# Optimization experiments

Hardware: AMD Instinct MI355X
Metric: run time of the kernel (lower is better)

Reference implementation:

```python
"""One inference step (DEPTH=1 layer) of a hybrid decoder: parallel gated branches of
(A) gated linear attention (GLA, per-token causal recurrence evaluated chunkwise) and
(B) a causal multi-scale pooling mixer (PoolFormer style), merged by per-channel sigmoid
gates and one output projection, followed by a squared-ReLU MLP, with pre-RMSNorm,
plain residual adds and one final RMSNorm.

Inputs:
  x_prompt   (BATCH, SEQ, D_MODEL)          new sequences, positions 0..SEQ-1
  x_sample   (DEC_BATCH, DEC_SEQ, D_MODEL)  new tokens at positions PAST_LEN..PAST_LEN+DEC_SEQ-1
  state_gla  (DEC_BATCH, GLA_HEADS, GLA_DK, GLA_DV)  GLA recurrent state after PAST_LEN tokens
  state_pool (DEC_BATCH, POOL_BUF, POOL_WIDTH)       last POOL_BUF pooling-branch input rows
  weights (shared by both groups)
Returns the tuple
  (y_prompt   (BATCH, SEQ, D_MODEL),
   y_sample   (DEC_BATCH, DEC_SEQ, D_MODEL),
   new_state_gla_prompt  (BATCH, GLA_HEADS, GLA_DK, GLA_DV),
   new_state_pool_prompt (BATCH, POOL_BUF, POOL_WIDTH),
   new_state_gla_sample  (DEC_BATCH, GLA_HEADS, GLA_DK, GLA_DV),
   new_state_pool_sample (DEC_BATCH, POOL_BUF, POOL_WIDTH))
"""
import jax, jax.numpy as jnp
from jax import lax
import numpy as np

D_MODEL = 2048
BATCH = 4
SEQ = 2048
DEPTH = 1
DEC_BATCH = 128
DEC_SEQ = 8
PAST_LEN = 16384

GLA_HEADS = 4
GLA_DK = D_MODEL // 2 // GLA_HEADS
GLA_DV = D_MODEL // GLA_HEADS
GATE_RANK = 16
GATE_TAU = 16.0
GLA_CHUNK = 64
POOL_WIDTH = D_MODEL // 2
POOL_GROUPS = 4
POOL_GROUP_W = POOL_WIDTH // POOL_GROUPS
POOL_OUT_GROUP_W = D_MODEL // POOL_GROUPS
POOL_WINDOWS = (2, 4, 8, 16)
POOL_BUF = max(POOL_WINDOWS) - 1
D_FF = 4 * D_MODEL
EPS = 1e-6

Q_W = GLA_HEADS * GLA_DK
K_W = GLA_HEADS * GLA_DK
V_W = GLA_HEADS * GLA_DV
R_W = GLA_HEADS * GLA_DV
A_W = GATE_RANK
U_W = POOL_WIDTH
GA_W = D_MODEL
GB_W = D_MODEL
IN_W = Q_W + K_W + V_W + R_W + A_W + U_W + GA_W + GB_W
IN_SPLITS = tuple(int(s) for s in np.cumsum([Q_W, K_W, V_W, R_W, A_W, U_W, GA_W]))


def rmsnorm(x, g):
    xf = x.astype(jnp.float32)
    y = xf * lax.rsqrt(jnp.mean(xf * xf, axis=-1, keepdims=True) + EPS)
    return (y * g.astype(jnp.float32)).astype(x.dtype)


def gla_scan(q, k, v, log_a, s0):
    """Per-token GLA recurrence S_t = diag(a_t) S_{t-1} + k_t^T v_t, o_t = q_t S_t,
    evaluated over blocks of GLA_CHUNK positions (exact, causal within each block).
    q,k,log_a: (B,T,H,DK); v: (B,T,H,DV); s0: (B,H,DK,DV)."""
    B, T = q.shape[0], q.shape[1]
    c = min(GLA_CHUNK, T)
    n = -(-T // c)
    pad = n * c - T

    def blocks(t):
        t = jnp.pad(t.astype(jnp.float32), ((0, 0), (0, pad), (0, 0), (0, 0)))
        return t.reshape(B, n, c, GLA_HEADS, t.shape[-1]).transpose(1, 0, 3, 2, 4)

    mask = jnp.tril(jnp.ones((c, c), dtype=bool))

    def step(S, inp):
        qc, kc, vc, ac = inp
        b = jnp.cumsum(ac, axis=2)
        diff = b[:, :, :, None, :] - b[:, :, None, :, :]
        decay = jnp.exp(jnp.where(mask[:, :, None], diff, -jnp.inf))
        scores = jnp.einsum('bhtd,bhsd,bhtsd->bhts', qc, kc, decay)
        o = (jnp.einsum('bhts,bhsv->bhtv', scores, vc)
             + jnp.einsum('bhtd,bhdv->bhtv', qc * jnp.exp(b), S))
        b_last = b[:, :, -1:, :]
        S_new = (jnp.exp(b_last[:, :, 0, :])[..., None] * S
                 + jnp.einsum('bhsd,bhsv->bhdv', kc * jnp.exp(b_last - b), vc))
        return S_new, o

    S, o = lax.scan(step, s0.astype(jnp.float32),
                    (blocks(q), blocks(k), blocks(v), blocks(log_a)))
    o = o.transpose(1, 0, 3, 2, 4).reshape(B, n * c, GLA_HEADS, GLA_DV)[:, :T]
    return o, S


def multiscale_pool(u, buf, start_pos):
    """Causal trailing-window means (windows 2/4/8/16 on four channel groups) minus the
    token itself, via cumulative sums over [buf; u]. u: (B,T,C); buf: (B,POOL_BUF,C).
    Windows at the sequence start average over the available positions only."""
    T = u.shape[1]
    ext = jnp.concatenate([buf.astype(jnp.float32), u.astype(jnp.float32)], axis=1)
    csum = jnp.pad(jnp.cumsum(ext, axis=1), ((0, 0), (1, 0), (0, 0)))
    pos = start_pos + jnp.arange(T) + 1
    outs = []
    for g, w in enumerate(POOL_WINDOWS):
        lo, hi = g * POOL_GROUP_W, (g + 1) * POOL_GROUP_W
        s = (csum[:, POOL_BUF + 1:POOL_BUF + 1 + T, lo:hi]
             - csum[:, POOL_BUF + 1 - w:POOL_BUF + 1 - w + T, lo:hi])
        cnt = jnp.minimum(pos, w).astype(jnp.float32)[None, :, None]
        outs.append(s / cnt)
    pooled = jnp.concatenate(outs, axis=-1)
    return (pooled - u.astype(jnp.float32)).astype(u.dtype)


def layer(x, s_gla0, pool_buf, start_pos, norm_mix_g, w_in, w_alpha_up, b_alpha,
          gla_norm_g, pool_w, pool_scale, w_out, norm_mlp_g, w_up, w_down, norm_final_g):
    B, T, _ = x.shape
    h = rmsnorm(x, norm_mix_g)
    z = h @ w_in
    q, k, v, r, a_lr, u, ga, gb = jnp.split(z, IN_SPLITS, axis=-1)
    q = q.reshape(B, T, GLA_HEADS, GLA_DK) * (GLA_DK ** -0.5)
    k = k.reshape(B, T, GLA_HEADS, GLA_DK)
    v = v.reshape(B, T, GLA_HEADS, GLA_DV)
    a_logit = (a_lr @ w_alpha_up + b_alpha).astype(jnp.float32)
    log_a = (jax.nn.log_sigmoid(a_logit) / GATE_TAU).reshape(B, T, GLA_HEADS, GLA_DK)
    o, s_gla = gla_scan(q, k, v, log_a, s0=s_gla0)
    o = rmsnorm(o, gla_norm_g).reshape(B, T, V_W).astype(x.dtype)
    o_a = o * jax.nn.silu(r)
    p = multiscale_pool(u, pool_buf, start_pos)
    o_b = jnp.einsum('btgc,gcd->btgd', p.reshape(B, T, POOL_GROUPS, POOL_GROUP_W),
                     pool_w).reshape(B, T, D_MODEL) * pool_scale
    m = jax.nn.sigmoid(ga) * o_a + jax.nn.sigmoid(gb) * o_b
    x = x + m @ w_out
    h2 = rmsnorm(x, norm_mlp_g)
    x = x + jnp.square(jax.nn.relu(h2 @ w_up)) @ w_down
    y = rmsnorm(x, norm_final_g)
    new_buf = jnp.concatenate([pool_buf.astype(u.dtype), u], axis=1)[:, -POOL_BUF:]
    return y, s_gla, new_buf


def setup_inputs(seed: int = 0) -> dict:
    key = jax.random.key(seed)
    ks = jax.random.split(key, 16)
    f32 = jnp.float32
    nrm = lambda k, shape, scale: jax.random.normal(k, shape, f32) * scale
    return {
        "x_prompt": nrm(ks[0], (BATCH, SEQ, D_MODEL), 1.0),
        "x_sample": nrm(ks[1], (DEC_BATCH, DEC_SEQ, D_MODEL), 1.0),
        "state_gla": nrm(ks[2], (DEC_BATCH, GLA_HEADS, GLA_DK, GLA_DV), 1.0),
        "state_pool": nrm(ks[3], (DEC_BATCH, POOL_BUF, POOL_WIDTH), 1.0),
        "norm_mix_g": 1.0 + nrm(ks[4], (D_MODEL,), 0.02),
        "w_in": nrm(ks[5], (D_MODEL, IN_W), D_MODEL ** -0.5),
        "w_alpha_up": nrm(ks[6], (GATE_RANK, Q_W), GATE_RANK ** -0.5),
        "b_alpha": nrm(ks[7], (Q_W,), 0.1),
        "gla_norm_g": 1.0 + nrm(ks[8], (GLA_DV,), 0.02),
        "pool_w": nrm(ks[9], (POOL_GROUPS, POOL_GROUP_W, POOL_OUT_GROUP_W), POOL_GROUP_W ** -0.5),
        "pool_scale": 1.0 + nrm(ks[10], (D_MODEL,), 0.1),
        "w_out": nrm(ks[11], (D_MODEL, D_MODEL), D_MODEL ** -0.5),
        "norm_mlp_g": 1.0 + nrm(ks[12], (D_MODEL,), 0.02),
        "w_up": nrm(ks[13], (D_MODEL, D_FF), D_MODEL ** -0.5),
        "w_down": nrm(ks[14], (D_FF, D_MODEL), D_FF ** -0.5),
        "norm_final_g": 1.0 + nrm(ks[15], (D_MODEL,), 0.02),
    }


def reference(x_prompt, x_sample, state_gla, state_pool, norm_mix_g, w_in, w_alpha_up,
              b_alpha, gla_norm_g, pool_w, pool_scale, w_out, norm_mlp_g, w_up, w_down,
              norm_final_g):
    params = (norm_mix_g, w_in, w_alpha_up, b_alpha, gla_norm_g, pool_w, pool_scale,
              w_out, norm_mlp_g, w_up, w_down, norm_final_g)
    y_p, y_s = x_prompt, x_sample
    s_gla_p = jnp.zeros((BATCH, GLA_HEADS, GLA_DK, GLA_DV), jnp.float32)
    buf_p = jnp.zeros((BATCH, POOL_BUF, POOL_WIDTH), x_prompt.dtype)
    s_gla_s, buf_s = state_gla, state_pool
    for _ in range(DEPTH):
        y_p, s_gla_p, buf_p = layer(y_p, s_gla_p, buf_p, 0, *params)
        y_s, s_gla_s, buf_s = layer(y_s, s_gla_s, buf_s, PAST_LEN, *params)
    return (y_p, y_s, s_gla_p, buf_p, s_gla_s, buf_s)
```

## Files before the change

### kernel.hip

```cpp
#include <hip/hip_runtime.h>
#include <cstdio>
#include <cstdint>

#ifndef PHMASK
#define PHMASK 0x1ff
#endif
#ifndef PROBE_MASK
#define PROBE_MASK 0
#endif
#ifndef PROBE_VAR
#define PROBE_VAR 0
#endif
#ifndef MK_N_LAUNCHES
#define MK_N_LAUNCHES 1
#endif

#define GAS __attribute__((address_space(1)))
#define LAS __attribute__((address_space(3)))
typedef unsigned short bf16;
typedef unsigned v4u __attribute__((ext_vector_type(4)));
typedef unsigned v2u __attribute__((ext_vector_type(2)));
typedef float f32x4 __attribute__((ext_vector_type(4)));
typedef float f32x2 __attribute__((ext_vector_type(2)));
typedef short bf16x8 __attribute__((ext_vector_type(8)));
// ... 478 lines not shown
                    const f32x4 v[2][2] = {{acc[ai][0][m][0], acc[ai][0][m][1]}, {acc[ai][1][m][0], acc[ai][1][m][1]}}; epi2_comp(X, cur, v, sq[k], ai, m, wr, wc, fr_, fq_); }
            } else if (cur.st == 0) { float sq[8]; f32x4 nv[2][2], pv[2][2];
                { const int cc = cur.pn * 256 + wc * 32 + 8 * fq_;
#pragma unroll
                for (int bj = 0; bj < 2; ++bj) { nv[bj][0] = *(gptr4)(X.gn + ((cc + bj * 128) & 511)); nv[bj][1] = *(gptr4)(X.gn + ((cc + bj * 128) & 511) + 4); pv[bj][0] = *(gptr4)(X.pscale + cc + bj * 128); pv[bj][1] = *(gptr4)(X.pscale + cc + bj * 128 + 4); } }
#pragma unroll
                for (int k = 0; k < 8; ++k) sq[k] = ((const float*)(X.ctl + CW_SSQ))[(cur.pm * 256 + (k >> 2) * 128 + wr * 64 + (k & 3) * 16 + fr_) * 4 + (cur.pn >> 1)];
#pragma unroll
                for (int k = 0; k < 8; ++k) { const int ai = k >> 2, m = k & 3;
                    const f32x4 v[2][2] = {{acc[ai][0][m][0], acc[ai][0][m][1]}, {acc[ai][1][m][0], acc[ai][1][m][1]}}; epi0_comp(X, cur, v, sq[k], nv, pv, ai, m, wr, wc, fr_, fq_); }
            } else {
#pragma unroll
            for (int ai = 0; ai < 2; ++ai)
#pragma unroll
                for (int m = 0; m < 4; ++m) { const f32x4 v[2][2] = {{acc[ai][0][m][0], acc[ai][0][m][1]}, {acc[ai][1][m][0], acc[ai][1][m][1]}}; olds[ai * 4 + m] = epi_rg(X, cur, v, ai, m, wr, wc, fr_, fq_); }
            }
            if (cur.st < 3) {
                const int widx = (cur.st == 0 ? CW_CNTP : (cur.st == 1 ? CW_CNT5 : CW_CNT6)) + 64 * cur.pm;
                if (early) pend = widx;
                else { asm volatile("s_waitcnt vmcnt(0)" ::: "memory"); if (lane == 0) __hip_atomic_fetch_add(X.ctl + widx, 1u, __ATOMIC_RELAXED, __HIP_MEMORY_SCOPE_AGENT); } }
        } else {
            const __amdgpu_buffer_rsrc_t rsl = __builtin_amdgcn_make_buffer_rsrc((void*)(X.ws + WS_SLAB + (size_t)(cur.r * 8 + cur.s) * 131072), (short)0, 131072, 0x00020000);
#pragma unroll
            for (int ai = 0; ai < 2; ++ai)
#pragma unroll
                for (int bj = 0; bj < 2; ++bj)
#pragma unroll
                    for (int m = 0; m < 4; ++m) st16_wt(rsl, (unsigned)((((ai * 2 + bj) * 4 + m)) * 8192 + tid * 16), pk8(acc[ai][bj][m][0], acc[ai][bj][m][1]));
            asm volatile("s_waitcnt vmcnt(0)" ::: "memory");
            if (lane == 0) __hip_atomic_fetch_add(X.ctl + CW_CNTS + 64 * cur.r, 1u, __ATOMIC_RELAXED, __HIP_MEMORY_SCOPE_AGENT);
            wait_count(X.ctl + CW_CNTS + 64 * cur.r, 64u, X.ctl + CW_TMO);
            const int rai = cur.s >> 2, rm = cur.s & 3;
            f32x4 v[2][2] = {{(f32x4){0.f, 0.f, 0.f, 0.f}, (f32x4){0.f, 0.f, 0.f, 0.f}}, {(f32x4){0.f, 0.f, 0.f, 0.f}, (f32x4){0.f, 0.f, 0.f, 0.f}}};
            const char* sb = (const char*)(X.ws + WS_SLAB) + (size_t)cur.r * 8 * 131072 + (size_t)((rai * 2) * 4 + rm) * 8192 + (size_t)tid * 16;
#pragma unroll
            for (int p = 0; p < 8; ++p)
#pragma unroll
                for (int bj = 0; bj < 2; ++bj) { const v4u x = *(const v4u*)(sb + (size_t)p * 131072 + (size_t)(bj * 4) * 8192);
                    v[bj][0] += (f32x4){bf2f(x.x & 0xffffu), bf2f(x.x >> 16), bf2f(x.y & 0xffffu), bf2f(x.y >> 16)};
                    v[bj][1] += (f32x4){bf2f(x.z & 0xffffu), bf2f(x.z >> 16), bf2f(x.w & 0xffffu), bf2f(x.w >> 16)}; }
            if (G != 256) (void)epi_rg(X, cur, v, rai, rm, wr, wc, fr_, fq_);
            else {
                LAS float* XP = (LAS float*)(lds + STAGE_BYTES); LAS float* XR = XP + 1024;
                v4u xr4[2]; x1_load(X, cur, rai, rm, wr, wc, fr_, fq_, xr4); const float ss = x2_rg(v, xr4);
                if (fq_ == 0) XP[(wr * 16 + fr_) * 4 + wc] = ss;
                PG8_WAIT_L(0); PG8_BAR; asm volatile("" ::: "memory");
                const int gi = (cur.pm - 32) * 8 + cur.s; float* xs4 = (float*)(X.ws + WS_XS4) + (size_t)gi * 256;
                if (tid < 32) { const f32x4 p4 = *(const LAS f32x4*)(XP + tid * 4); __hip_atomic_store(xs4 + cur.pn * 32 + tid, (p4[0] + p4[1]) + (p4[2] + p4[3]), __ATOMIC_RELAXED, __HIP_MEMORY_SCOPE_AGENT);
                    asm volatile("s_waitcnt vmcnt(0)" ::: "memory");
                    if (lane == 0) __hip_atomic_fetch_add(X.ctl + CW_CNT8 + 64 * gi, 1u, __ATOMIC_RELAXED, __HIP_MEMORY_SCOPE_AGENT); }
                wait_count(X.ctl + CW_CNT8 + 64 * gi, 8u, X.ctl + CW_TMO);
                if (tid < 32) { float tot = 0.f;
#pragma unroll
                    for (int q = 0; q < 8; ++q) tot += xs4[q * 32 + tid];
                    XR[tid] = __builtin_amdgcn_rsqf(tot * (1.f / DM) + EPS); }
                PG8_WAIT_L(0); PG8_BAR; asm volatile("" ::: "memory");
                y_rg(X, cur, v, XR[wr * 16 + fr_], rai, rm, wr, wc, fr_, fq_);
            }
        }
        if (!has_next) break;
#pragma unroll
        for (int a = 0; a < 2; ++a)
#pragma unroll
            for (int b = 0; b < 2; ++b)
#pragma unroll
                for (int m = 0; m < 4; ++m)
#pragma unroll
                    for (int n = 0; n < 2; ++n) acc[a][b][m][n] = (f32x4){0.f, 0.f, 0.f, 0.f};
        cur = nxt; ++ui;
        if (early) { cA = nA; cB = nB; clA = nlA; clB = nlB; if (wr == 1) PG8_BAR; }
        else { PG8_WAIT_V(0); PG8_BAR; cA = GS_ABASE(cur); cB = GS_BBASE(cur); clA = GS_LDA(cur); clB = GS_LDB(cur); GS_PROLOGUE(); }
    }
    PG8_WAIT_V(0);
    PG8_BAR;
#undef GS_PROLOGUE
#undef GS_LDA
#undef GS_LDB
#undef GS_ABASE
#undef GS_BBASE
#undef PG8_SA
#undef PG8_SB
#undef PG8_STAGE
#undef PG8_LDA
#undef PG8_LDB
#undef PG8_MMA
#undef PG8_WAIT_V
#undef PG8_WAIT_L
#undef PG8_BAR
#undef PG8_SCHED
}
}

#define XB_TMO      128
#define XB_XCNT(j)  (256  + 64 * (j))
#define XB_XSUB(j)  (1280 + 64 * (j))
#define XB_XGEN(j)  (2304 + 64 * (j))
#define XB_TOP      3328
#define XB_TOPGEN   3392
#define XCD_BAR_WORDS 3456
#define XB_SPIN_CAP (1u << 18)
__device__ __forceinline__ unsigned xb_ld(unsigned* p)              { return __hip_atomic_load(p, __ATOMIC_RELAXED, __HIP_MEMORY_SCOPE_AGENT); }
__device__ __forceinline__ unsigned xb_add(unsigned* p, unsigned v) { return __hip_atomic_fetch_add(p, v, __ATOMIC_RELAXED, __HIP_MEMORY_SCOPE_AGENT); }
__device__ __forceinline__ unsigned xb_xcc_id() { return (unsigned)__builtin_amdgcn_s_getreg((3 << 11) | 20) & 0xFu; }
#define XB_SPIN(cond, bar) do { unsigned _sp = 0; while (cond) { __builtin_amdgcn_s_sleep(1); \
    if ((++_sp & 255u) == 0u) { if (xb_ld(&(bar)[XB_TMO])) break; if (_sp > XB_SPIN_CAP) { atomicAdd(&(bar)[XB_TMO], 1u); break; } } } } while (0)
struct XcdBarrier { unsigned* bar; unsigned x; volatile LAS unsigned* st; };
__device__ __forceinline__ XcdBarrier xcd_barrier_post(unsigned* bar, volatile LAS unsigned* st) {
    XcdBarrier b; b.bar = bar; b.x = xb_xcc_id(); b.st = st;
    if (threadIdx.x == 0) (void)xb_add(&bar[XB_XCNT(b.x)], 1u);
    return b;
}
__device__ __forceinline__ void xcd_barrier_complete(unsigned* bar, unsigned x, unsigned& nloc, unsigned& nx) {
    const unsigned G = gridDim.x * gridDim.y * gridDim.z;
    unsigned sum, cnt, mine, sp = 0u;
    for (;;) {
        sum = 0u; cnt = 0u; mine = 0u;
#pragma unroll
        for (unsigned j = 0; j < 16; ++j) { const unsigned c = xb_ld(&bar[XB_XCNT(j)]); sum += c; cnt += (c > 0u) ? 1u : 0u; mine = (j == x) ? c : mine; }
        if (sum == G) break;
        __builtin_amdgcn_s_sleep(1);
        if ((++sp & 255u) == 0u) { if (xb_ld(&bar[XB_TMO])) break; if (sp > XB_SPIN_CAP) { atomicAdd(&bar[XB_TMO], 1u); break; } }
    }
    nloc = mine > 0u ? mine : 1u; nx = cnt > 0u ? cnt : 1u;
}
__device__ __forceinline__ void xcd_barrier(const XcdBarrier& b) {
    asm volatile("s_waitcnt vmcnt(0)" ::: "memory");
    __syncthreads();
    if (threadIdx.x == 0) {
        unsigned* bar = b.bar;
        __builtin_amdgcn_s_waitcnt(0);
        unsigned nloc = b.st[0], nx = b.st[1];
        if (nloc == 0u) { xcd_barrier_complete(bar, b.x, nloc, nx); b.st[0] = nloc; b.st[1] = nx; }
        const unsigned old = xb_add(&bar[XB_XSUB(b.x)], 1u);
        const unsigned gen = old / nloc;
        if (old + 1u == (gen + 1u) * nloc) {
            __builtin_amdgcn_fence(__ATOMIC_RELEASE, "agent");
            asm volatile("s_waitcnt vmcnt(0)" ::: "memory");
            const unsigned og = xb_add(&bar[XB_TOP], 1u);
            const unsigned tg = og / nx;
            if (og + 1u == (tg + 1u) * nx) xb_add(&bar[XB_TOPGEN], 1u);
            else XB_SPIN(xb_ld(&bar[XB_TOPGEN]) == tg, bar);
            __builtin_amdgcn_fence(__ATOMIC_ACQUIRE, "agent");
            xb_add(&bar[XB_XGEN(b.x)], 1u);
            asm volatile("s_waitcnt vmcnt(0)" ::: "memory");
        } else {
            XB_SPIN(xb_ld(&bar[XB_XGEN(b.x)]) == gen, bar);
            __builtin_amdgcn_fence(__ATOMIC_ACQUIRE, "agent");
            asm volatile("s_waitcnt vmcnt(0)" ::: "memory");
        }
    }
    __syncthreads();
}

struct Frame {
    LAS unsigned char* lds;
    volatile LAS unsigned* MISC;
    unsigned* ctl;
    int tid, lane, wave, vcu, G;
    float* out; unsigned char* ws;
    __device__ __forceinline__ const float* inp(int k) const { const LAS unsigned* t = (const LAS unsigned*)(lds + PTAB_OFF) + 2 * k;
        const unsigned lo = __builtin_amdgcn_readfirstlane(t[0]), hi = __builtin_amdgcn_readfirstlane(t[1]); return (const float*)(((unsigned long long)hi << 32) | lo); }
};

template <bool SCALE>
__device__ __forceinline__ void tr_item(const float* W, int ldw, int scol, int ncols, const float* ks, bf16* WT, int ldt, int drow, int k0, LAS float* scr, int lane) {
    const int j = lane & 31, jc = (j < ncols) ? j : 0;
    const float* src = W + (size_t)(k0 + (lane >> 5)) * ldw + scol + jc;
    float v[32];
#pragma unroll
    for (int i = 0; i < 32; ++i) v[i] = src[(size_t)(2 * i) * ldw];
    if (SCALE) {
#pragma unroll
        for (int i = 0; i < 32; ++i) v[i] *= ks[k0 + 2 * i + (lane >> 5)]; }
    const float msk = (j < ncols) ? 1.f : 0.f;
#pragma unroll
    for (int i = 0; i < 32; ++i) scr[(2 * i + (lane >> 5)) * 33 + j] = v[i] * msk;
    LDS_WAIT(); asm volatile("" ::: "memory");
    const int c = lane & 7;
#pragma unroll
    for (int jj = 0; jj < 4; ++jj) { const int n = (lane >> 3) + 8 * jj; const LAS float* s = scr + (8 * c) * 33 + n;
        v4u o; o.x = cvt_pk_bf16(s[0 * 33], s[1 * 33]); o.y = cvt_pk_bf16(s[2 * 33], s[3 * 33]); o.z = cvt_pk_bf16(s[4 * 33], s[5 * 33]); o.w = cvt_pk_bf16(s[6 * 33], s[7 * 33]);
        *(v4u*)(WT + (size_t)(drow + n) * ldt + k0 + 8 * c) = o; }
    LDS_WAIT(); asm volatile("" ::: "memory");
}
__device__ __forceinline__ void p0_prologue(Frame& F, const int part, const int gw, const int NGW) {
    LAS float* scr = (LAS float*)(F.lds + F.wave * 16384);
    const int lane = F.lane;
    constexpr int I_IN = 32 * 360, I_OUT = 32 * 64, I_UP = 32 * 256, I_DN = 128 * 64, I_PL = 4 * 64;
    constexpr int NITEMS = I_IN + I_OUT + I_UP + I_DN + I_PL;
    unsigned char* ws = F.ws;
    for (int it = (part == 0 ? 0 : I_IN) + gw; it < (part == 0 ? I_IN : NITEMS); it += NGW) {
        int r = it;
        if (r < I_IN) { const int kb = r / 360, nb = r % 360, n0 = nb * 32; int scol, nc;
            if (n0 < 4096) { scol = n0; nc = 32; }
            else if (n0 < 8192) { const int t = (n0 - 4096) >> 8, w = (n0 - 4096) & 255; scol = (w < 128) ? 4096 + 128 * t + w : 7184 + 128 * t + (w - 128); nc = 32; }
            else if (n0 < 9216) { scol = 6160 + (n0 - 8192); nc = 32; }
            else if (n0 < 11264) { scol = 9232 + (n0 - 9216); nc = 32; }
            else if (n0 == 11264) { scol = 6144; nc = 16; } else { scol = 0; nc = 0; }
            tr_item<false>(F.inp(5), INW, scol, nc, nullptr, (bf16*)(ws + WS_WIN), DM, n0, kb * 64, scr, lane); continue; } r -= I_IN;
        if (r < I_OUT) { const int kb = r / 64, nb = r % 64; tr_item<false>(F.inp(11), DM, nb * 32, 32, nullptr, (bf16*)(ws + WS_WOUT), DM, nb * 32, kb * 64, scr, lane); continue; } r -= I_OUT;
        if (r < I_UP) { const int kb = r / 256, nb = r % 256; tr_item<true>(F.inp(13), FF, nb * 32, 32, F.inp(12), (bf16*)(ws + WS_WUP), DM, nb * 32, kb * 64, scr, lane); continue; } r -= I_UP;
        if (r < I_DN) { const int kb = r / 64, nb = r % 64; tr_item<false>(F.inp(14), DM, nb * 32, 32, nullptr, (bf16*)(ws + WS_WDN), FF, nb * 32, kb * 64, scr, lane); continue; } r -= I_DN;
        { const int gi = r / 64, q = r % 64, kb = q / 16, nb = q % 16; tr_item<false>(F.inp(9) + (size_t)gi * 256 * 512, 512, nb * 32, 32, nullptr, (bf16*)(ws + WS_WPOOL), 256, gi * 512 + nb * 32, kb * 64, scr, lane); }
    }
    if (part != 0) return;
    f32x4 gv[8];
#pragma unroll
    for (int j = 0; j < 8; ++j) gv[j] = ((const f32x4*)F.inp(4))[64 * j + lane];
    bf16* Hb = (bf16*)(ws + WS_H);
    for (int m = gw; m < M; m += NGW) {
        const float* xrow = (m < NP) ? F.inp(0) + (size_t)m * DM : F.inp(1) + (size_t)(m - NP) * DM;
        const f32x4* xr = (const f32x4*)xrow + lane; f32x4 v[8]; float s = 0.f;
#pragma unroll
        for (int j = 0; j < 8; ++j) { v[j] = xr[64 * j]; s += (v[j][0] * v[j][0] + v[j][1] * v[j][1]) + (v[j][2] * v[j][2] + v[j][3] * v[j][3]); }
        const float rs = __builtin_amdgcn_rsqf(wave_sum(s) * (1.f / DM) + EPS);
        v2u* o8 = (v2u*)(Hb + (size_t)m * DM) + lane;
#pragma unroll
        for (int j = 0; j < 8; ++j) { const f32x4 y = v[j] * rs * gv[j]; v2u w; w.x = cvt_pk_bf16(y[0], y[1]); w.y = cvt_pk_bf16(y[2], y[3]); o8[64 * j] = w; }
    }
}

constexpr int QP = 264;
constexpr int VP = 520;
__device__ __forceinline__ void gla_prep_item(Frame& F, int item) {
    const int c = item >> 2, h = item & 3, tid = F.tid, lane = F.lane, wid = F.wave;
    const bool smp = c >= NCH_P; const int r0 = c * 64;
    unsigned char* ws = F.ws;
    LAS bf16* Qs = (LAS bf16*)F.lds; LAS bf16* Ks = Qs + 64 * QP; LAS float* ALRs = (LAS float*)(F.lds + 67584); LAS float* TOT = (LAS float*)(F.lds + 71680); LAS bf16* Vs = (LAS bf16*)(F.lds + 72704);
    const bf16* Qg = (const bf16*)(ws + WS_Q); const bf16* Kg = (const bf16*)(ws + WS_K); const bf16* Vg = (const bf16*)(ws + WS_V);
#pragma unroll
    for (int j = 0; j < 4; ++j) { const int p = tid + 512 * j, row = p >> 5, c16 = p & 31;
        *(LAS v4u*)(Qs + row * QP + c16 * 8) = *(const v4u*)(Qg + (size_t)(r0 + row) * 1024 + h * 256 + c16 * 8);
        *(LAS v4u*)(Ks + row * QP + c16 * 8) = *(const v4u*)(Kg + (size_t)(r0 + row) * 1024 + h * 256 + c16 * 8); }
    if (tid < 256) *(LAS v4u*)(ALRs + tid * 4) = *(const v4u*)((const float*)(ws + WS_ALR) + (size_t)r0 * 16 + tid * 4);
    if (!smp) {
#pragma unroll
        for (int j = 0; j < 8; ++j) { const int p = tid + 512 * j, row = p >> 6, c16 = p & 63;
            *(LAS v4u*)(Vs + row * VP + c16 * 8) = *(const v4u*)(Vg + (size_t)(r0 + row) * 2048 + h * 512 + c16 * 8); } }
    const int d = tid & 255, half = tid >> 8;
    float wup[16];
#pragma unroll
    for (int j = 0; j < 16; ++j) wup[j] = F.inp(6)[j * 1024 + h * 256 + d];
    const float ba = F.inp(7)[h * 256 + d];
    __syncthreads();
    float bl[32]; float run = 0.f;
#pragma unroll
    for (int i = 0; i < 32; ++i) { const int t = 32 * half + i; float a = ba;
#pragma unroll
        for (int j4 = 0; j4 < 4; ++j4) { const f32x4 al = *(const LAS f32x4*)(ALRs + t * 16 + 4 * j4); a += al[0] * wup[4 * j4] + al[1] * wup[4 * j4 + 1] + al[2] * wup[4 * j4 + 2] + al[3] * wup[4 * j4 + 3]; }
        const float la = (fminf(a, 0.f) - __logf(1.f + __expf(-fabsf(a)))) * 0.0625f;
        if (smp && (i & 7) == 0) run = 0.f;
        run += la; bl[i] = run; }
    if (half == 0) TOT[d] = run;
    __syncthreads();
    if (!smp && half == 1) { const float off = TOT[d];
#pragma unroll
        for (int i = 0; i < 32; ++i) bl[i] += off; }
    unsigned kk[16];
#pragma unroll
    for (int i = 0; i < 32; i += 2) {
        const int t = 32 * half + i;
        const float e0 = __expf(bl[i]), e1 = __expf(bl[i + 1]), n0 = __expf(-bl[i]), n1 = __expf(-bl[i + 1]);
        const float q0 = bf2f(Qs[t * QP + d]) * e0, q1 = bf2f(Qs[(t + 1) * QP + d]) * e1;
        const float k0 = bf2f(Ks[t * QP + d]) * n0, k1 = bf2f(Ks[(t + 1) * QP + d]) * n1;
        const unsigned qp = cvt_pk_bf16(q0, q1), kp = cvt_pk_bf16(k0, k1);
        Qs[t * QP + d] = (bf16)(qp & 0xffffu); Qs[(t + 1) * QP + d] = (bf16)(qp >> 16);
        Ks[t * QP + d] = (bf16)(kp & 0xffffu); Ks[(t + 1) * QP + d] = (bf16)(kp >> 16);
        kk[i >> 1] = kp; }
    { bf16* ktt = (bf16*)(ws + WS_KTT) + ((size_t)(c * 4 + h) * 256 + d) * 64 + 32 * half;
#pragma unroll
        for (int j = 0; j < 4; ++j) *(v4u*)(ktt + 8 * j) = (v4u){kk[4 * j], kk[4 * j + 1], kk[4 * j + 2], kk[4 * j + 3]}; }
    if (!smp) { if (half == 1) ((float*)(ws + WS_EBP))[(size_t)c * 1024 + h * 256 + d] = __expf(bl[31]); }
    else {
#pragma unroll
        for (int j = 0; j < 4; ++j) ((float*)(ws + WS_EBS))[(size_t)((c - NCH_P) * 8 + 4 * half + j) * 1024 + h * 256 + d] = __expf(bl[8 * j + 7]); }
    __syncthreads();
    { bf16* QTg = (bf16*)(ws + WS_QT);
#pragma unroll
        for (int j = 0; j < 4; ++j) { const int p = tid + 512 * j, row = p >> 5, c16 = p & 31;
            *(v4u*)(QTg + (size_t)(r0 + row) * 1024 + h * 256 + c16 * 8) = *(const LAS v4u*)(Qs + row * QP + c16 * 8); } }
    { const int g = lane >> 4, cc = lane & 15, mt = wid >> 1, nt0 = 2 * (wid & 1);
        f32x4 pa[2] = {(f32x4){0.f, 0.f, 0.f, 0.f}, (f32x4){0.f, 0.f, 0.f, 0.f}};
#pragma unroll
        for (int ks = 0; ks < 8; ++ks) { const bf16x8 a = *(const LAS bf16x8*)(Qs + (16 * mt + cc) * QP + 32 * ks + 8 * g);
#pragma unroll
            for (int n = 0; n < 2; ++n) { const bf16x8 b = *(const LAS bf16x8*)(Ks + (16 * (nt0 + n) + cc) * QP + 32 * ks + 8 * g);
                pa[n] = __builtin_amdgcn_mfma_f32_16x16x32_bf16(a, b, pa[n], 0, 0, 0); } }
        bf16* PSg = (bf16*)(ws + WS_PS) + (size_t)(c * 4 + h) * 4096;
#pragma unroll
        for (int n = 0; n < 2; ++n)
#pragma unroll
            for (int r = 0; r < 4; ++r) { const int t = 16 * mt + 4 * g + r, s = 16 * (nt0 + n) + cc; const bool ok = (s <= t) && (!smp || ((s >> 3) == (t >> 3)));
                PSg[t * 64 + s] = (bf16)f2bf(ok ? pa[n][r] : 0.f); } }
    if (!smp) { unsigned vv[32];
#pragma unroll
        for (int s = 0; s < 64; s += 2) vv[s >> 1] = (unsigned)Vs[s * VP + tid] | ((unsigned)Vs[(s + 1) * VP + tid] << 16);
        bf16* vt = (bf16*)(ws + WS_VT) + ((size_t)(c * 4 + h) * 512 + tid) * 64;
#pragma unroll
        for (int j = 0; j < 8; ++j) *(v4u*)(vt + 8 * j) = (v4u){vv[4 * j], vv[4 * j + 1], vv[4 * j + 2], vv[4 * j + 3]}; }
    __syncthreads();
}
__device__ __forceinline__ void pool_prep(Frame& F, const int bi, const int nb) {
    unsigned char* ws = F.ws; const bf16* U = (const bf16*)(ws + WS_U); bf16* PB = (bf16*)(ws + WS_PB); const float* sp = F.inp(3);
    const int gt = bi * 512 + F.tid, NT = nb * 512;
    for (int idx = gt; idx < M * 128; idx += NT) {
        const int row = idx >> 7, cg = idx & 127, ch = cg * 8, w = 2 << (cg >> 5);
        int t, nvalid; const float* hist = sp; float cnt;
        if (row < NP) { t = row & (SEQ - 1); nvalid = (t + 1 < w) ? t + 1 : w; cnt = (float)nvalid; }
        else { const int rs = row - NP; t = rs & 7; nvalid = (t + 1 < w) ? t + 1 : w; cnt = (float)w; hist = sp + (size_t)((rs >> 3) * 15 + 15) * 1024 + ch; }
        v4u xu[16];
#pragma unroll
        for (int i = 0; i < 16; ++i) xu[i] = *(const v4u*)(U + (size_t)(row - (i < nvalid ? i : 0)) * 1024 + ch);
        float acc[8] = {0.f, 0.f, 0.f, 0.f, 0.f, 0.f, 0.f, 0.f};
        if (row >= NP && nvalid < w) {
            for (int i = nvalid; i < w; ++i) { const float* q = hist + (ptrdiff_t)(t - i) * 1024; const f32x4 a = *(const f32x4*)q, bb = *(const f32x4*)(q + 4);
#pragma unroll
                for (int j = 0; j < 4; ++j) { acc[j] += a[j]; acc[4 + j] += bb[j]; } } }
        float u0[8];
#pragma unroll
        for (int i = 0; i < 16; ++i) { const float mk = (i < nvalid) ? 1.f : 0.f; const unsigned xs[4] = {xu[i].x, xu[i].y, xu[i].z, xu[i].w};
#pragma unroll
            for (int j = 0; j < 4; ++j) { const float a = bf2f(xs[j] & 0xffffu), b = bf2f(xs[j] >> 16); acc[2 * j] += a * mk; acc[2 * j + 1] += b * mk; if (i == 0) { u0[2 * j] = a; u0[2 * j + 1] = b; } } }
        const float ic = __builtin_amdgcn_rcpf(cnt); v4u o;
        o.x = cvt_pk_bf16(acc[0] * ic - u0[0], acc[1] * ic - u0[1]); o.y = cvt_pk_bf16(acc[2] * ic - u0[2], acc[3] * ic - u0[3]);
        o.z = cvt_pk_bf16(acc[4] * ic - u0[4], acc[5] * ic - u0[5]); o.w = cvt_pk_bf16(acc[6] * ic - u0[6], acc[7] * ic - u0[7]);
        *(v4u*)(PB + (size_t)row * 1024 + ch) = o;
    }
    float* out = F.out;
    for (int idx = gt; idx < (4 + 128) * 15 * 128; idx += NT) {
        const int cg = idx & 127, rj = idx >> 7, ch = cg * 8; f32x4 a, b; float* dst;
        if (rj < 60) { const int bb = rj / 15, j = rj % 15; const v4u x = *(const v4u*)(U + (size_t)(bb * SEQ + SEQ - 15 + j) * 1024 + ch);
            a = (f32x4){bf2f(x.x & 0xffffu), bf2f(x.x >> 16), bf2f(x.y & 0xffffu), bf2f(x.y >> 16)}; b = (f32x4){bf2f(x.z & 0xffffu), bf2f(x.z >> 16), bf2f(x.w & 0xffffu), bf2f(x.w >> 16)};
            dst = out + OUT_BUFP + (size_t)rj * 1024 + ch; }
        else { const int r2 = rj - 60, bb = r2 / 15, j = r2 % 15;
            if (j < 7) { const float* q = sp + (size_t)(bb * 15 + j + 8) * 1024 + ch; a = *(const f32x4*)q; b = *(const f32x4*)(q + 4); }
            else { const v4u x = *(const v4u*)(U + (size_t)(NP + bb * 8 + j - 7) * 1024 + ch);
                a = (f32x4){bf2f(x.x & 0xffffu), bf2f(x.x >> 16), bf2f(x.y & 0xffffu), bf2f(x.y >> 16)}; b = (f32x4){bf2f(x.z & 0xffffu), bf2f(x.z >> 16), bf2f(x.w & 0xffffu), bf2f(x.w >> 16)}; }
            dst = out + OUT_BUFS + (size_t)r2 * 1024 + ch; }
        *(f32x4*)dst = a; *(f32x4*)(dst + 4) = b;
    }
}

constexpr int KP = 72;
__device__ __forceinline__ void gla_chain(Frame& F, int cb, float* SSQ, const int pvar) {
    int tid_ = F.tid; asm volatile("" : "+v"(tid_));
    const int b = (cb & 15) >> 2, h = cb & 3, vs = cb >> 4, tid = tid_, lane = tid_ & 63, wid = F.wave;
    const int g = lane >> 4, c = lane & 15, dh = wid >> 2, vg = wid & 3, dbase = dh * 128;
    unsigned char* ws = F.ws;
    LAS bf16* Qs = (LAS bf16*)F.lds; LAS bf16* Kt = (LAS bf16*)(F.lds + 33792); LAS bf16* Ps = (LAS bf16*)(F.lds + 70656); LAS bf16* Vt = (LAS bf16*)(F.lds + 79872);
    LAS float* EB = (LAS float*)(F.lds + 98304); LAS float* Ored = (LAS float*)(F.lds + 99328);
    const bf16* QTg = (const bf16*)(ws + WS_QT); const bf16* KTTg = (const bf16*)(ws + WS_KTT); const bf16* PSg = (const bf16*)(ws + WS_PS); const bf16* VTg = (const bf16*)(ws + WS_VT);
    const float* EBg = (const float*)(ws + WS_EBP); bf16* OG = (bf16*)(ws + WS_OG);
    f32x4 S[8][2];
#pragma unroll
    for (int i = 0; i < 8; ++i) { S[i][0] = (f32x4){0.f, 0.f, 0.f, 0.f}; S[i][1] = (f32x4){0.f, 0.f, 0.f, 0.f}; }
    v4u pq[4], pk[4], pp, pv[2]; float pe = 0.f;
    const unsigned t16 = (unsigned)tid * 16u, qoff = (unsigned)(tid >> 5) * 2048u + (unsigned)(tid & 31) * 16u;
    const unsigned lq = (unsigned)(tid >> 5) * (QP * 2) + (unsigned)(tid & 31) * 16u, lk = (unsigned)(tid >> 3) * (KP * 2) + (unsigned)(tid & 7) * 16u;
#define CH_LOAD_A(n) do { const int ci_ = b * 32 + (n); const char* qb_ = (const char*)QTg + ((size_t)ci_ * 65536 + h * 256) * 2; const char* pb_ = (const char*)PSg + (size_t)(ci_ * 4 + h) * 8192; \
        _Pragma("unroll") for (int j = 0; j < 4; ++j) pq[j] = *(const v4u*)(qb_ + j * 32768 + qoff); \
        pp = *(const v4u*)(pb_ + t16); } while (0)
#define CH_LOAD_B(n) do { const int ci_ = b * 32 + (n); const char* kb_ = (const char*)KTTg + (size_t)(ci_ * 4 + h) * 32768; const char* vb_ = (const char*)VTg + ((size_t)(ci_ * 4 + h) * 512 + vs * 128) * 128; \
        _Pragma("unroll") for (int j = 0; j < 4; ++j) pk[j] = *(const v4u*)(kb_ + j * 8192 + t16); \
        _Pragma("unroll") for (int j = 0; j < 2; ++j) pv[j] = *(const v4u*)(vb_ + j * 8192 + t16); \
        if (tid < 256) pe = *(const float*)((const char*)(EBg + (size_t)ci_ * 1024 + h * 256) + (unsigned)tid * 4u); } while (0)
#define CH_LDG(n, grp) do { const int ci_ = b * 32 + (n); const char* qb_ = (const char*)QTg + ((size_t)ci_ * 65536 + h * 256) * 2; const char* pb_ = (const char*)PSg + (size_t)(ci_ * 4 + h) * 8192; \
        const char* kb_ = (const char*)KTTg + (size_t)(ci_ * 4 + h) * 32768; const char* vb_ = (const char*)VTg + ((size_t)(ci_ * 4 + h) * 512 + vs * 128) * 128; \
        if ((grp) == 0) { pq[0] = *(const v4u*)(qb_ + qoff); pq[1] = *(const v4u*)(qb_ + 32768 + qoff); pk[0] = *(const v4u*)(kb_ + t16); } \
        if ((grp) == 1) { pq[2] = *(const v4u*)(qb_ + 2 * 32768 + qoff); pq[3] = *(const v4u*)(qb_ + 3 * 32768 + qoff); pk[1] = *(const v4u*)(kb_ + 8192 + t16); } \
        if ((grp) == 2) { pk[2] = *(const v4u*)(kb_ + 2 * 8192 + t16); pk[3] = *(const v4u*)(kb_ + 3 * 8192 + t16); pp = *(const v4u*)(pb_ + t16); } \
        if ((grp) == 3) { pv[0] = *(const v4u*)(vb_ + t16); pv[1] = *(const v4u*)(vb_ + 8192 + t16); if (tid < 256) pe = *(const float*)((const char*)(EBg + (size_t)ci_ * 1024 + h * 256) + (unsigned)tid * 4u); } \
        asm volatile("" ::: "memory"); } while (0)
#define CH_STORE() do { \
        _Pragma("unroll") for (int j = 0; j < 4; ++j) { *(LAS v4u*)((LAS char*)Qs + j * (16 * QP * 2) + lq) = pq[j]; *(LAS v4u*)((LAS char*)Kt + j * (64 * KP * 2) + lk) = pk[j]; } \
        *(LAS v4u*)((LAS char*)Ps + lk) = pp; \
        _Pragma("unroll") for (int j = 0; j < 2; ++j) *(LAS v4u*)((LAS char*)Vt + j * (64 * KP * 2) + lk) = pv[j]; \
        if (tid < 256) EB[tid] = pe; } while (0)
    CH_LOAD_A(0); CH_LOAD_B(0); CH_STORE(); __syncthreads();
    for (int n = 0; n < 32; ++n) {
        const bool ldn = (n + 1 < 32) && !(pvar & 4);
        if (ldn) CH_LDG(n + 1, 0);
        f32x4 oT[2][4];
#pragma unroll
        for (int vt = 0; vt < 2; ++vt)
#pragma unroll
            for (int tt = 0; tt < 4; ++tt) oT[vt][tt] = (f32x4){0.f, 0.f, 0.f, 0.f};
        {
            bf16x8 qf[4], va[2], pb[4];
#define CH_QLOAD(dst, ks_) do { _Pragma("unroll") for (int tt = 0; tt < 4; ++tt) { const LAS bf16* qp = Qs + (16 * tt + c) * QP + dbase + 32 * (ks_) + 4 * g; \
                const v2u q0 = *(const LAS v2u*)qp, q1 = *(const LAS v2u*)(qp + 16); dst[tt] = __builtin_bit_cast(bf16x8, ((v4u){q0.x, q0.y, q1.x, q1.y})); } } while (0)
#pragma unroll
            for (int ks = 0; ks < 4; ++ks) {
                if (ks == 2 && ldn) CH_LDG(n + 1, 1);
                CH_QLOAD(qf, ks);
                if (ks == 3) {
#pragma unroll
                    for (int vt = 0; vt < 2; ++vt) va[vt] = *(const LAS bf16x8*)(Vt + (32 * vg + 16 * vt + c) * KP + 32 * dh + 8 * g);
#pragma unroll
                    for (int tt = 0; tt < 4; ++tt) pb[tt] = *(const LAS bf16x8*)(Ps + (16 * tt + c) * KP + 32 * dh + 8 * g); }
                bf16x8 sa[2];
#pragma unroll
                for (int vt = 0; vt < 2; ++vt) { const f32x4 lo = S[2 * ks][vt], hi = S[2 * ks + 1][vt];
                    v4u w; w.x = cvt_pk_bf16(lo[0], lo[1]); w.y = cvt_pk_bf16(lo[2], lo[3]); w.z = cvt_pk_bf16(hi[0], hi[1]); w.w = cvt_pk_bf16(hi[2], hi[3]); sa[vt] = __builtin_bit_cast(bf16x8, w); }
#pragma unroll
                for (int tt = 0; tt < 4; ++tt)
#pragma unroll
                    for (int vt = 0; vt < 2; ++vt) oT[vt][tt] = __builtin_amdgcn_mfma_f32_16x16x32_bf16(sa[vt], qf[tt], oT[vt][tt], 0, 0, 0);
            }
#undef CH_QLOAD
#pragma unroll
            for (int tt = 0; tt < 4; ++tt)
#pragma unroll
                for (int vt = 0; vt < 2; ++vt) oT[vt][tt] = __builtin_amdgcn_mfma_f32_16x16x32_bf16(va[vt], pb[tt], oT[vt][tt], 0, 0, 0);
        }
        if (ldn) CH_LDG(n + 1, 2);
        {
#pragma unroll
            for (int vt = 0; vt < 2; ++vt)
#pragma unroll
                for (int t2 = 0; t2 < 2; ++t2) { const int tt = 2 * (1 - dh) + t2;
#pragma unroll
                    for (int r = 0; r < 4; ++r) Ored[((dh * 4 + vg) * 16 + (vt * 2 + t2) * 4 + r) * 64 + lane] = (dh == 0) ? oT[vt][2 + t2][r] : oT[vt][t2][r]; } }
        __syncthreads();
        if (ldn) CH_LDG(n + 1, 3);
        {
            bf16x8 vb[2][2], ka[4];
#define CH_KLOAD(dst, ks_, mg_) do { _Pragma("unroll") for (int q = 0; q < 4; ++q) dst[q] = *(const LAS bf16x8*)(Kt + (dbase + 16 * (4 * (mg_) + q) + c) * KP + 32 * (ks_) + 8 * g); } while (0)
#pragma unroll
            for (int ks = 0; ks < 2; ++ks)
#pragma unroll
                for (int vt = 0; vt < 2; ++vt) vb[ks][vt] = *(const LAS bf16x8*)(Vt + (32 * vg + 16 * vt + c) * KP + 32 * ks + 8 * g);
#pragma unroll
            for (int st = 0; st < 4; ++st) { const int ks = st >> 1, mg = st & 1;
                CH_KLOAD(ka, ks, mg);
#pragma unroll
                for (int q = 0; q < 4; ++q)
#pragma unroll
                    for (int vt = 0; vt < 2; ++vt) S[4 * mg + q][vt] = __builtin_amdgcn_mfma_f32_16x16x32_bf16(ka[q], vb[ks][vt], S[4 * mg + q][vt], 0, 0, 0); }
#undef CH_KLOAD
        }
#pragma unroll
        for (int md = 0; md < 8; ++md) { const f32x4 e = *(const LAS f32x4*)(EB + dbase + 16 * md + 4 * g); S[md][0] *= e; S[md][1] *= e; }
        {
            const int rowb = b * SEQ + n * 64;
            char* ogb = (char*)OG + ((size_t)rowb * 2048 + h * 512 + vs * 128 + 32 * vg) * 2; char* sqb = (char*)(SSQ + (size_t)rowb * 4 + h);
            const unsigned ogl = (unsigned)c * 4096u + (unsigned)g * 8u, sql = (unsigned)c * 16u;
#pragma unroll
            for (int t2 = 0; t2 < 2; ++t2) { float ss = 0.f; const int tt = 2 * dh + t2;
#pragma unroll
                for (int vt = 0; vt < 2; ++vt) { f32x4 o = (dh == 0) ? oT[vt][t2] : oT[vt][2 + t2];
#pragma unroll
                    for (int r = 0; r < 4; ++r) { o[r] += Ored[(((1 - dh) * 4 + vg) * 16 + (vt * 2 + t2) * 4 + r) * 64 + lane]; ss += o[r] * o[r]; }
                    v2u w; w.x = cvt_pk_bf16(o[0], o[1]); w.y = cvt_pk_bf16(o[2], o[3]);
                    *(v2u*)(ogb + tt * 65536 + vt * 32 + ogl) = w; }
                ss += __shfl_xor(ss, 16); ss += __shfl_xor(ss, 32);
                if (g == 0) atomicAdd((float*)(sqb + tt * 256 + sql), ss); } }
        __syncthreads();
        if (n + 1 < 32 && !(pvar & 4)) { CH_STORE(); }
        __syncthreads();
    }
#undef CH_LOAD_A
#undef CH_LOAD_B
#undef CH_STORE
    float* sg = F.out + OUT_SGP + (size_t)(b * 4 + h) * 256 * 512;
#pragma unroll
    for (int md = 0; md < 8; ++md)
#pragma unroll
        for (int vt = 0; vt < 2; ++vt)
#pragma unroll
            for (int r = 0; r < 4; ++r) sg[(size_t)(dbase + 16 * md + 4 * g + r) * 512 + vs * 128 + 32 * vg + 16 * vt + c] = S[md][vt][r];
}
__device__ __forceinline__ void gla_sample_unit(Frame& F, int u, float* SSQ) {
    const int b = u >> 3, h = (u >> 1) & 3, vh = u & 1, tid = F.tid, lane = F.lane, wid = F.wave;
    unsigned char* ws = F.ws;
    const int row0 = NP + b * 8, cs = NCH_P + (b >> 3), si = (b & 7) * 8;
    const float* Sin = F.inp(2) + (size_t)(b * 4 + h) * 256 * 512 + vh * 256 + 4 * lane;
    float* Sout = F.out + OUT_SGS + (size_t)(b * 4 + h) * 256 * 512 + vh * 256 + 4 * lane;
    f32x4 sva[4], svb[4], svc[4];
#define SMP_LOAD(dst, r_) do { _Pragma("unroll") for (int j = 0; j < 4; ++j) dst[j] = __builtin_nontemporal_load((const f32x4*)(Sin + (size_t)(wid + 8 * ((r_) + j)) * 512)); } while (0)
    SMP_LOAD(sva, 0); SMP_LOAD(svb, 4); SMP_LOAD(svc, 8);
    LAS float* QK = (LAS float*)F.lds; LAS float* EBs = (LAS float*)(F.lds + 16384); LAS float* Ored = (LAS float*)(F.lds + 17408);
    { const int d = tid & 255;
        if (tid < 256) { const bf16* qt = (const bf16*)(ws + WS_QT) + (size_t)row0 * 1024 + h * 256 + d; f32x4 a, bq;
#pragma unroll
            for (int t = 0; t < 4; ++t) { a[t] = bf2f(qt[(size_t)t * 1024]); bq[t] = bf2f(qt[(size_t)(t + 4) * 1024]); }
            *(LAS f32x4*)(QK + d * 16) = a; *(LAS f32x4*)(QK + d * 16 + 4) = bq;
            EBs[d] = ((const float*)(ws + WS_EBS))[(size_t)b * 1024 + h * 256 + d]; }
        else { const v4u x = *(const v4u*)((const bf16*)(ws + WS_KTT) + ((size_t)(cs * 4 + h) * 256 + d) * 64 + si);
            *(LAS f32x4*)(QK + d * 16 + 8) = (f32x4){bf2f(x.x & 0xffffu), bf2f(x.x >> 16), bf2f(x.y & 0xffffu), bf2f(x.y >> 16)};
            *(LAS f32x4*)(QK + d * 16 + 12) = (f32x4){bf2f(x.z & 0xffffu), bf2f(x.z >> 16), bf2f(x.w & 0xffffu), bf2f(x.w >> 16)}; } }
    f32x4 v[8], o[8];
    { const bf16* Vg = (const bf16*)(ws + WS_V) + (size_t)row0 * 2048 + h * 512 + vh * 256 + 4 * lane;
#pragma unroll
        for (int s = 0; s < 8; ++s) { const v2u x = *(const v2u*)(Vg + (size_t)s * 2048); v[s] = (f32x4){bf2f(x.x & 0xffffu), bf2f(x.x >> 16), bf2f(x.y & 0xffffu), bf2f(x.y >> 16)}; o[s] = (f32x4){0.f, 0.f, 0.f, 0.f}; } }
    __syncthreads();
#define SMP_COMP(src, r_) do { _Pragma("unroll") for (int j = 0; j < 4; ++j) { const int d = wid + 8 * ((r_) + j); \
            const f32x4 q0 = *(const LAS f32x4*)(QK + d * 16), q1 = *(const LAS f32x4*)(QK + d * 16 + 4), k0 = *(const LAS f32x4*)(QK + d * 16 + 8), k1 = *(const LAS f32x4*)(QK + d * 16 + 12); \
            const float e = EBs[d]; f32x4 sn = src[j]; \
            _Pragma("unroll") for (int s = 0; s < 4; ++s) { sn += v[s] * k0[s]; o[s] += src[j] * q0[s]; } \
            _Pragma("unroll") for (int s = 0; s < 4; ++s) { sn += v[s + 4] * k1[s]; o[s + 4] += src[j] * q1[s]; } \
            __builtin_nontemporal_store(sn * e, (f32x4*)(Sout + (size_t)d * 512)); } } while (0)
    SMP_COMP(sva, 0); SMP_LOAD(sva, 12);
    SMP_COMP(svb, 4); SMP_LOAD(svb, 16);
    SMP_COMP(svc, 8); SMP_LOAD(svc, 20);
    SMP_COMP(sva, 12); SMP_LOAD(sva, 24);
    SMP_COMP(svb, 16); SMP_LOAD(svb, 28);
    SMP_COMP(svc, 20);
    SMP_COMP(sva, 24);
    SMP_COMP(svb, 28);
#undef SMP_LOAD
#undef SMP_COMP
#pragma unroll
    for (int t = 0; t < 8; ++t) *(LAS f32x4*)(Ored + (wid * 8 + t) * 256 + 4 * lane) = o[t];
    __syncthreads();
    { const int t = wid; f32x4 ot = (f32x4){0.f, 0.f, 0.f, 0.f};
#pragma unroll
        for (int w = 0; w < 8; ++w) ot += *(const LAS f32x4*)(Ored + (w * 8 + t) * 256 + 4 * lane);
        const v4u px = *(const v4u*)((const bf16*)(ws + WS_PS) + ((size_t)(cs * 4 + h) * 64 + si + t) * 64 + si);
        const float pr[8] = {bf2f(px.x & 0xffffu), bf2f(px.x >> 16), bf2f(px.y & 0xffffu), bf2f(px.y >> 16), bf2f(px.z & 0xffffu), bf2f(px.z >> 16), bf2f(px.w & 0xffffu), bf2f(px.w >> 16)};
#pragma unroll
        for (int s = 0; s < 8; ++s) ot += v[s] * pr[s];
        v2u w2; w2.x = cvt_pk_bf16(ot[0], ot[1]); w2.y = cvt_pk_bf16(ot[2], ot[3]);
        *(v2u*)((bf16*)(ws + WS_OG) + (size_t)(row0 + t) * 2048 + h * 512 + vh * 256 + 4 * lane) = w2;
        const float ss = wave_sum((ot[0] * ot[0] + ot[1] * ot[1]) + (ot[2] * ot[2] + ot[3] * ot[3]));
        if (lane == 0) atomicAdd(SSQ + (size_t)(row0 + t) * 4 + h, ss); }
    __syncthreads();
}

__device__ __forceinline__ void final_norm(Frame& F, float* dst) {
    const int gw = F.vcu * NWAVES + F.wave, NGW = F.G * NWAVES, lane = F.lane; const float* SSQ2 = (const float*)(F.ctl + CW_SSQ2);
    f32x4 gv[8];
#pragma unroll
    for (int j = 0; j < 8; ++j) gv[j] = ((const f32x4*)F.inp(15))[64 * j + lane];
    for (int m = gw; m < M; m += NGW) { const float rs = __builtin_amdgcn_rsqf(SSQ2[m] * (1.f / DM) + EPS); const f32x4* xr = (const f32x4*)(F.out + OUT_Y + (size_t)m * DM) + lane; f32x4* xw = (f32x4*)(dst + (size_t)m * DM) + lane;
#pragma unroll
        for (int j = 0; j < 8; ++j) xw[64 * j] = xr[64 * j] * rs * gv[j]; }
}

struct Args { const float* in[16]; float* out; unsigned char* ws; int ph_lo, ph_hi; };
__global__ void __launch_bounds__(NWAVES * 64, 2) mk_fwd(Args args) {
    extern __shared__ __attribute__((aligned(16))) unsigned char lds[];
    Frame F;
    F.lds = (LAS unsigned char*)lds; F.MISC = (volatile LAS unsigned*)(F.lds + MISC_OFF);
    F.tid = threadIdx.x; F.lane = F.tid & 63; F.wave = __builtin_amdgcn_readfirstlane(F.tid >> 6);
    F.G = gridDim.x; { const int bx = blockIdx.x; F.vcu = (F.G % 8 == 0) ? (bx % 8) * (F.G / 8) + bx / 8 : bx; }
    F.out = args.out; F.ws = args.ws; F.ctl = (unsigned*)(args.ws + WS_CTL);
    for (int u = F.tid; u < (LDS_BYTES - LDSCTL_OFF) / 4; u += NWAVES * 64) ((LAS unsigned*)(F.lds + LDSCTL_OFF))[u] = 0u;
    __syncthreads();
    if (F.tid < 16) ((LAS unsigned long long*)(F.lds + PTAB_OFF))[F.tid] = (unsigned long long)args.in[F.tid];
    __syncthreads();
    const int lo = args.ph_lo, hi = args.ph_hi;
    const bool use_bar = (hi - lo) > 1;
    XcdBarrier bar; bar.bar = F.ctl + CW_BAR; bar.x = 0; bar.st = nullptr;
    if (use_bar) bar = xcd_barrier_post(F.ctl + CW_BAR, F.MISC + 8);
#define IN(k) (((PHMASK >> (k)) & 1) && lo <= (k) && (k) < hi)
#define SEAM(k) do { if (IN(k) && IN((k) + 1)) xcd_barrier(bar); } while (0)
    unsigned char* ws = args.ws;
    const int bx = (int)blockIdx.x;

#define REPS(k) (((PROBE_MASK >> (k)) & 1) ? 2 : 1)
#define LASTREP(k, r) ((r) == REPS(k) - 1)
#define REPBAR(k, r) do { if (!LASTREP(k, r) && use_bar) xcd_barrier(bar); } while (0)
    float* dummy = (float*)(ws + WS_DUMMY);
    if (IN(0)) for (int r = 0; r < REPS(0); ++r) { p0_prologue(F, 0, F.vcu * NWAVES + F.wave, F.G * NWAVES); REPBAR(0, r); } SEAM(0);
    if (IN(1)) for (int r = 0; r < REPS(1); ++r) { pg8::Gemm g{(const bf16*)(ws + WS_H), (const bf16*)(ws + WS_WIN), DM, DM, DM, 0}; pg8::StaticOrder S; S.init(M, NIN, F.G, bx);
        EpiIn E{ws}; pg8::gemm_phase(F.lds, g, S, E);
        if (LASTREP(1, r)) {
            const int nt_ = (M / 256) * (NIN / 256), full = nt_ / F.G, rem = nt_ - full * F.G;
            __syncthreads();
            if (rem == 0 || rem >= F.G) p0_prologue(F, 1, bx * NWAVES + F.wave, F.G * NWAVES);
            else if (bx >= rem) p0_prologue(F, 1, (bx - rem) * NWAVES + F.wave, (F.G - rem) * NWAVES); }
        REPBAR(1, r); } SEAM(1);
    if (IN(2)) for (int r = 0; r < REPS(2); ++r) { for (int it = bx; it < NCH * 4; it += F.G) gla_prep_item(F, it);
        { const int n3 = NCH * 4 - 2 * F.G;
          if (F.G == 256 && n3 > 0 && n3 < F.G) { if (bx >= n3) pool_prep(F, bx - n3, F.G - n3); } else pool_prep(F, bx, F.G); }
        REPBAR(2, r); } SEAM(2);
    if (IN(3))
#pragma unroll
    for (int r = 0; r < REPS(3); ++r) {
        float* SSQ = LASTREP(3, r) ? (float*)(F.ctl + CW_SSQ) : dummy;
        const int pv = LASTREP(3, r) ? 0 : PROBE_VAR;
        if (!(pv & 2)) {
        if (bx < 64) gla_chain(F, bx, SSQ, pv);
        }
        __syncthreads();
        if (!(pv & 1))
        for (;;) { if (F.tid == 0) F.MISC[0] = atomicAdd(F.ctl + CW_WORK + 64 * r, 1u); __syncthreads(); const int u = (int)F.MISC[0]; __syncthreads(); if (u >= 1024) break; gla_sample_unit(F, u, SSQ); }
        REPBAR(3, r);
    }
    if (IN(3) && IN(5)) xcd_barrier(bar);
    if (IN(5)) { gs::Ctx X{ws, F.inp(0), F.inp(1), F.out, F.ctl, F.inp(8), F.inp(10), F.inp(15)}; gs::gemm_stream(F.lds, X, F.G, bx); }
    if (IN(5) && IN(8) && F.G != 256) xcd_barrier(bar);
    if (IN(8) && F.G != 256) { final_norm(F, F.out + OUT_Y); }
#undef IN
#undef SEAM
#undef REPS
#undef LASTREP
#undef REPBAR
}

extern "C" void kernel_launch(void* const* d_in, const int* in_sizes, int n_in, void* d_out, int out_size, void* d_ws, size_t ws_size, hipStream_t stream) {
    static int grid = 0;
    if (grid == 0) {
        if (n_in != 16 || (size_t)out_size != OUT_END || ws_size < WS_END) { fprintf(stderr, "kernel_launch: unexpected shapes (n_in %d, out %d, ws %zu); nothing launched\n", n_in, out_size, ws_size); grid = -1; return; }
        int dev = 0, cus = 0, per_cu = 0;
        if (hipGetDevice(&dev) != hipSuccess || hipDeviceGetAttribute(&cus, hipDeviceAttributeMultiprocessorCount, dev) != hipSuccess) { grid = -1; return; }
        if (hipFuncSetAttribute((const void*)mk_fwd, hipFuncAttributeMaxDynamicSharedMemorySize, LDS_BYTES) != hipSuccess) { fprintf(stderr, "kernel_launch: hipFuncSetAttribute failed\n"); grid = -1; return; }
        if (hipOccupancyMaxActiveBlocksPerMultiprocessor(&per_cu, (const void*)mk_fwd, NWAVES * 64, LDS_BYTES) != hipSuccess || per_cu < 1) { fprintf(stderr, "kernel_launch: occupancy query says %d blocks per CU; nothing launched\n", per_cu); (void)hipGetLastError(); grid = -1; return; }
        grid = cus;
        if (grid < 72 || grid > 4096) { fprintf(stderr, "kernel_launch: unexpected CU count %d\n", cus); grid = -1; return; }
    }
    if (grid < 0) return;
    (void)hipMemsetAsync((char*)d_ws + WS_CTL, 0, CTL_ZERO_BYTES, stream);
    Args a{};
    for (int i = 0; i < 16; ++i) a.in[i] = (const float*)d_in[i];
    a.out = (float*)d_out; a.ws = (unsigned char*)d_ws;
#if MK_N_LAUNCHES == 1
    a.ph_lo = 0; a.ph_hi = NPHASES;
    hipLaunchKernelGGL(mk_fwd, dim3(grid), dim3(NWAVES * 64), LDS_BYTES, stream, a);
#else
    for (int p = 0; p < NPHASES; ++p) { a.ph_lo = p; a.ph_hi = p + 1; hipLaunchKernelGGL(mk_fwd, dim3(grid), dim3(NWAVES * 64), LDS_BYTES, stream, a); }
#endif
}
```

Before: 1.215 ms.

## Compute prompt pooling with sliding-window running sums per wave segment

When the grid has 192 blocks, the first 128 blocks compute the prompt rows' causal window averages with a running sum over 16-row segments, adding the new row and subtracting the row that leaves the window. This replaces the previous up-to-16 loads per output row. The remaining blocks handle the decode rows and the state copy-out through a rebalanced strided split. In exchange the code is more complex, has a separate layout-dependent path, and the running sum can accumulate rounding slightly differently.

```diff
diff --git a/kernel.hip b/kernel.hip
--- a/kernel.hip
+++ b/kernel.hip
@@ -804,8 +804,33 @@
 }
 __device__ __forceinline__ void pool_prep(Frame& F, const int bi, const int nb) {
     unsigned char* ws = F.ws; const bf16* U = (const bf16*)(ws + WS_U); bf16* PB = (bf16*)(ws + WS_PB); const float* sp = F.inp(3);
-    const int gt = bi * 512 + F.tid, NT = nb * 512;
-    for (int idx = gt; idx < M * 128; idx += NT) {
+    const bool fast = (nb == 192);
+    if (fast && bi < 128) {
+        const int W = bi * 8 + F.wave, q = W & 3, w = 2 << q, lane = F.lane;
+        const int seg = 2 * (W >> 2) + (lane >> 5), ch = (32 * q + (lane & 31)) * 8, row0 = seg * 16, t0 = row0 & (SEQ - 1);
+        const bf16* up = U + (size_t)row0 * 1024 + ch; bf16* pp = PB + (size_t)row0 * 1024 + ch;
+        float acc[8] = {0.f, 0.f, 0.f, 0.f, 0.f, 0.f, 0.f, 0.f};
+#define PL_ACC(vv_, sg) do { const v4u t4_ = (vv_); const unsigned xs_[4] = {t4_.x, t4_.y, t4_.z, t4_.w}; _Pragma("unroll") for (int j = 0; j < 4; ++j) { acc[2 * j] += (sg) * bf2f(xs_[j] & 0xffffu); acc[2 * j + 1] += (sg) * bf2f(xs_[j] >> 16); } } while (0)
+        for (int i0 = 1; i0 < w; i0 += 4) { v4u x[4];
+#pragma unroll
+            for (int k = 0; k < 4; ++k) { const int i = i0 + k; x[k] = *(const v4u*)(up - (size_t)((i < w && t0 - i >= 0) ? i : 0) * 1024); }
+#pragma unroll
+            for (int k = 0; k < 4; ++k) { const int i = i0 + k; PL_ACC(x[k], (i < w && t0 - i >= 0) ? 1.f : 0.f); } }
+#pragma unroll 1
+        for (int r0 = 0; r0 < 16; r0 += 4) { v4u xn[4], xl[4];
+#pragma unroll
+            for (int k = 0; k < 4; ++k) { const int r = r0 + k; xn[k] = *(const v4u*)(up + (size_t)r * 1024); xl[k] = *(const v4u*)(up + (size_t)((r > 0 && t0 + r - w >= 0) ? r - w : r) * 1024); }
+#pragma unroll
+            for (int k = 0; k < 4; ++k) { const int r = r0 + k, t = t0 + r; PL_ACC(xn[k], 1.f); PL_ACC(xl[k], (r > 0 && t - w >= 0) ? -1.f : 0.f);
+                const float ic = __builtin_amdgcn_rcpf((float)((t + 1 < w) ? t + 1 : w)); const unsigned xs[4] = {xn[k].x, xn[k].y, xn[k].z, xn[k].w}; v4u o;
+                o.x = cvt_pk_bf16(acc[0] * ic - bf2f(xs[0] & 0xffffu), acc[1] * ic - bf2f(xs[0] >> 16)); o.y = cvt_pk_bf16(acc[2] * ic - bf2f(xs[1] & 0xffffu), acc[3] * ic - bf2f(xs[1] >> 16));
+                o.z = cvt_pk_bf16(acc[4] * ic - bf2f(xs[2] & 0xffffu), acc[5] * ic - bf2f(xs[2] >> 16)); o.w = cvt_pk_bf16(acc[6] * ic - bf2f(xs[3] & 0xffffu), acc[7] * ic - bf2f(xs[3] >> 16));
+                *(v4u*)(pp + (size_t)r * 1024) = o; } }
+#undef PL_ACC
+    }
+    const int sh0 = fast ? (bi < 128 ? bi : 128 + 3 * (bi - 128)) : bi, nsh = fast ? (bi < 128 ? 1 : 3) : 1, NT = (fast ? 320 : nb) * 512;
+    for (int sh = sh0; sh < sh0 + nsh; ++sh)
+    for (int idx = sh * 512 + F.tid + (fast ? NP * 128 : 0); idx < M * 128; idx += NT) {
         const int row = idx >> 7, cg = idx & 127, ch = cg * 8, w = 2 << (cg >> 5);
         int t, nvalid; const float* hist = sp; float cnt;
         if (row < NP) { t = row & (SEQ - 1); nvalid = (t + 1 < w) ? t + 1 : w; cnt = (float)nvalid; }
@@ -829,7 +854,8 @@
         *(v4u*)(PB + (size_t)row * 1024 + ch) = o;
     }
     float* out = F.out;
-    for (int idx = gt; idx < (4 + 128) * 15 * 128; idx += NT) {
+    for (int sh = sh0; sh < sh0 + nsh; ++sh)
+    for (int idx = sh * 512 + F.tid; idx < (4 + 128) * 15 * 128; idx += NT) {
         const int cg = idx & 127, rj = idx >> 7, ch = cg * 8; f32x4 a, b; float* dst;
         if (rj < 60) { const int bb = rj / 15, j = rj % 15; const v4u x = *(const v4u*)(U + (size_t)(bb * SEQ + SEQ - 15 + j) * 1024 + ch);
             a = (f32x4){bf2f(x.x & 0xffffu), bf2f(x.x >> 16), bf2f(x.y & 0xffffu), bf2f(x.y >> 16)}; b = (f32x4){bf2f(x.z & 0xffffu), bf2f(x.z >> 16), bf2f(x.w & 0xffffu), bf2f(x.w >> 16)};
```

After: 1.214 ms. About the same (-0.1%).
